# Kernel optimization log

Measured on AMD Instinct MI355X. Metric: run time of the kernel, lower is better.

## Reference

```python
import math
import jax, jax.numpy as jnp
from jax import lax
import numpy as np

D_MODEL = 2048
BATCH = 8
SEQ = 4096
DEPTH = 4

N_MEM = 256
D_MIX = D_MODEL
GROUP_W = D_MIX // 4
GLA_HEADS = 4
GLA_DV = GROUP_W // GLA_HEADS
GLA_DK = GLA_DV // 2
GLA_QK = GLA_HEADS * GLA_DK
GLA_V = GLA_HEADS * GLA_DV
GLA_RANK = 16
GLA_GATE_NORM = 16.0
GLA_CHUNK = 64
FNET_GROUPS = 4
FNET_CH = GROUP_W // FNET_GROUPS
HY_W = GROUP_W
HY_ORDER = 2
HY_BANDS = 16
HY_EMB = 2 * HY_BANDS + 1
HY_FFN = 64
HY_DECAY_SLOW = -math.log(1e-2) / 1.5
HY_DECAY_FAST = -math.log(1e-2) / 0.3
SC_W = GROUP_W
SHORT_W = 3
IN_SPLITS = (GLA_QK, GLA_QK, GLA_V, GLA_V, 2 * GLA_RANK, GROUP_W, 3 * HY_W, 3 * SC_W)
D_IN = 2 * GLA_QK + 2 * GLA_V + 2 * GLA_RANK + GROUP_W + 3 * HY_W + 3 * SC_W
XA_HEADS = 4
XA_HD = D_MODEL // XA_HEADS
D_FF = ((8 * D_MODEL // 3 + 255) // 256) * 256
EPS = 1e-6


def rms_norm(x, g):
    xf = x.astype(jnp.float32)
    y = xf * lax.rsqrt(jnp.mean(xf * xf, axis=-1, keepdims=True) + EPS)
    return (y * g.astype(jnp.float32)).astype(x.dtype)


def short_conv(u, w):
    up = jnp.pad(u, ((0, 0), (1, 1), (0, 0)))
    return up[:, :-2] * w[0] + up[:, 1:-1] * w[1] + up[:, 2:] * w[2]


def gla_direction(q, k, v, gk, strict):
    bsz, seq, heads, dk = q.shape
    dv = v.shape[-1]
    n = seq // GLA_CHUNK
    rs = lambda t: t.reshape(bsz, n, GLA_CHUNK, heads, t.shape[-1])
    q, k, v, gk = rs(q), rs(k), rs(v), rs(gk)
    b = jnp.cumsum(gk, axis=2)
    b_last = b[:, :, -1]
    b_ref = b[:, :, GLA_CHUNK // 2:GLA_CHUNK // 2 + 1]
    scores = jnp.einsum('bnihk,bnjhk->bnhij', q * jnp.exp(b - b_ref), k * jnp.exp(b_ref - b))
    mask = jnp.tril(jnp.ones((GLA_CHUNK, GLA_CHUNK), dtype=bool), k=-1 if strict else 0)
    scores = jnp.where(mask, scores, 0.0)
    o_intra = jnp.einsum('bnhij,bnjhv->bnihv', scores, v)
    u = jnp.einsum('bnchk,bnchv->bnhkv', k * jnp.exp(b_last[:, :, None] - b), v)
    decay = jnp.exp(b_last)

    def step(state, inp):
        d, un = inp
        return state * d[..., None] + un, state

    init = jnp.zeros((bsz, heads, dk, dv), dtype=jnp.float32)
    _, states = lax.scan(step, init, (jnp.moveaxis(decay, 1, 0), jnp.moveaxis(u, 1, 0)))
    states = jnp.moveaxis(states, 0, 1)
    o_inter = jnp.einsum('bnchk,bnhkv->bnchv', q * jnp.exp(b), states)
    return (o_intra + o_inter).reshape(bsz, seq, heads, dv)


def gla_mixer(q, k, v, g, lr, gk_w, gk_b, norm_g):
    f32 = jnp.float32
    bsz, seq, _ = q.shape
    heads = lambda t, d: t.astype(f32).reshape(bsz, seq, GLA_HEADS, d)
    q = heads(q, GLA_DK) * GLA_DK ** -0.5
    k = heads(k, GLA_DK)
    v = heads(v, GLA_DV)
    lr = lr.astype(f32)
    gk_fwd = jax.nn.log_sigmoid(lr[..., :GLA_RANK] @ gk_w[0].astype(f32) + gk_b[0].astype(f32)) / GLA_GATE_NORM
    gk_bwd = jax.nn.log_sigmoid(lr[..., GLA_RANK:] @ gk_w[1].astype(f32) + gk_b[1].astype(f32)) / GLA_GATE_NORM
    gk_fwd = gk_fwd.reshape(bsz, seq, GLA_HEADS, GLA_DK)
    gk_bwd = gk_bwd.reshape(bsz, seq, GLA_HEADS, GLA_DK)
    flip = lambda t: jnp.flip(t, axis=1)
    o = gla_direction(q, k, v, gk_fwd, False) + flip(gla_direction(flip(q), flip(k), flip(v), flip(gk_bwd), True))
    o = rms_norm(o, norm_g) * jax.nn.silu(heads(g, GLA_DV))
    return o.reshape(bsz, seq, GLA_V)


def fnet_mixer(u):
    bsz, seq, _ = u.shape
    uf = u.astype(jnp.float32).reshape(bsz, seq, FNET_GROUPS, FNET_CH)
    return jnp.fft.fftn(uf, axes=(1, 3), norm='ortho').real.reshape(bsz, seq, GROUP_W)


def hyena_position_features(seq):
    pos = jnp.arange(seq, dtype=jnp.float32)
    t = pos / seq
    f = jnp.linspace(1e-4, HY_BANDS - 1, HY_BANDS, dtype=jnp.float32)
    ang = (2.0 * math.pi * t)[:, None] * f[None, :]
    return jnp.concatenate([t[:, None], jnp.cos(ang), -jnp.sin(ang)], axis=-1)


def hyena_filters(feats, w1, b1, w2, b2, w3, freq, decay):
    f32 = jnp.float32
    seq = feats.shape[0]
    freq = freq.astype(f32)
    h = jnp.sin(freq * (feats @ w1.astype(f32) + b1.astype(f32)))
    h = jnp.sin(freq * (h @ w2.astype(f32) + b2.astype(f32)))
    h = h @ w3.astype(f32)
    window = jnp.exp(-feats[:, :1] * jnp.abs(decay.astype(f32).reshape(-1)))
    h = (h * window).reshape(seq, HY_ORDER, 2, HY_W)
    h_fwd, h_bwd = h[:, :, 0], h[:, :, 1]
    two_sided = jnp.concatenate([h_fwd, jnp.zeros_like(h_fwd[:1]), h_bwd[:0:-1]], axis=0)
    return jnp.moveaxis(jnp.fft.rfft(two_sided, axis=0), 1, 0)


def long_conv(z, filt, skip):
    seq = z.shape[1]
    zf = jnp.fft.rfft(z, n=2 * seq, axis=1)
    y = jnp.fft.irfft(zf * filt[None], n=2 * seq, axis=1)[:, :seq]
    return y + z * skip.astype(jnp.float32)


def hyena_mixer(u, conv_w, filt, skip):
    u = short_conv(u, conv_w).astype(jnp.float32)
    v, x1, x2 = jnp.split(u, 3, axis=-1)
    z = x1 * long_conv(v, filt[0], skip[0])
    return x2 * long_conv(z, filt[1], skip[1])


def shortconv_mixer(u, conv_w):
    b, c, h = jnp.split(u, 3, axis=-1)
    return b * short_conv(c * h, conv_w)


def cross_attention(h, mem_n, w_q, w_kv, w_o):
    bsz, seq, _ = h.shape
    n_mem = mem_n.shape[1]
    q = (h @ w_q).reshape(bsz, seq, XA_HEADS, XA_HD)
    k, v = jnp.split(mem_n @ w_kv, 2, axis=-1)
    k = k.reshape(bsz, n_mem, XA_HEADS, XA_HD)
    v = v.reshape(bsz, n_mem, XA_HEADS, XA_HD)
    s = jnp.einsum('bshd,bmhd->bhsm', q, k).astype(jnp.float32) * XA_HD ** -0.5
    p = jax.nn.softmax(s, axis=-1).astype(v.dtype)
    o = jnp.einsum('bhsm,bmhd->bshd', p, v).reshape(bsz, seq, D_MODEL)
    return o @ w_o


def swiglu(h, w_gate_up, w_down):
    gate, up = jnp.split(h @ w_gate_up, 2, axis=-1)
    return (jax.nn.silu(gate) * up) @ w_down


def setup_inputs(seed: int = 0) -> dict:
    key = jax.random.key(seed)
    ks = jax.random.split(key, 32)
    nrm = lambda k, shape, scale: jax.random.normal(k, shape, dtype=jnp.float32) * scale
    gain = lambda k, shape: 1.0 + 0.02 * jax.random.normal(k, shape, dtype=jnp.float32)
    decay_base = jnp.linspace(HY_DECAY_SLOW, HY_DECAY_FAST, HY_W, dtype=jnp.float32)
    return {
        'x': nrm(ks[0], (BATCH, SEQ, D_MODEL), 1.0),
        'mem': nrm(ks[1], (BATCH, N_MEM, D_MODEL), 1.0),
        'norm_g': gain(ks[2], (DEPTH, 3, D_MODEL)),
        'w_in': nrm(ks[3], (DEPTH, D_MODEL, D_IN), D_MODEL ** -0.5),
        'gla_gk_w': nrm(ks[4], (DEPTH, 2, GLA_RANK, GLA_QK), GLA_RANK ** -0.5),
        'gla_gk_b': nrm(ks[5], (DEPTH, 2, GLA_QK), 0.1),
        'gla_norm_g': gain(ks[6], (DEPTH, GLA_DV)),
        'hy_conv_w': nrm(ks[7], (DEPTH, SHORT_W, 3 * HY_W), SHORT_W ** -0.5),
        'hy_ffn_w1': nrm(ks[8], (DEPTH, HY_EMB, HY_FFN), HY_EMB ** -0.5),
        'hy_ffn_b1': nrm(ks[9], (DEPTH, HY_FFN), 0.02),
        'hy_ffn_w2': nrm(ks[10], (DEPTH, HY_FFN, HY_FFN), HY_FFN ** -0.5),
        'hy_ffn_b2': nrm(ks[11], (DEPTH, HY_FFN), 0.02),
        'hy_ffn_w3': nrm(ks[12], (DEPTH, HY_FFN, HY_ORDER * 2 * HY_W), 0.1 * HY_FFN ** -0.5),
        'hy_sin_freq': gain(ks[13], (DEPTH, HY_FFN)),
        'hy_decay': decay_base * gain(ks[14], (DEPTH, HY_ORDER, 2, HY_W)),
        'hy_skip': nrm(ks[15], (DEPTH, HY_ORDER, HY_W), 1.0),
        'sc_conv_w': nrm(ks[16], (DEPTH, SHORT_W, SC_W), SHORT_W ** -0.5),
        'grp_norm_g': gain(ks[17], (DEPTH, 3, GROUP_W)),
        'w_out': nrm(ks[18], (DEPTH, D_MIX, D_MODEL), D_MIX ** -0.5),
        'mem_norm_g': gain(ks[19], (D_MODEL,)),
        'w_xq': nrm(ks[20], (DEPTH, D_MODEL, D_MODEL), D_MODEL ** -0.5),
        'w_xkv': nrm(ks[21], (DEPTH, D_MODEL, 2 * D_MODEL), D_MODEL ** -0.5),
        'w_xo': nrm(ks[22], (DEPTH, D_MODEL, D_MODEL), D_MODEL ** -0.5),
        'w_gate_up': nrm(ks[23], (DEPTH, D_MODEL, 2 * D_FF), D_MODEL ** -0.5),
        'w_down': nrm(ks[24], (DEPTH, D_FF, D_MODEL), D_FF ** -0.5),
        'final_norm_g': gain(ks[25], (D_MODEL,)),
    }


def reference(x, mem, norm_g, w_in, gla_gk_w, gla_gk_b, gla_norm_g, hy_conv_w, hy_ffn_w1, hy_ffn_b1,
              hy_ffn_w2, hy_ffn_b2, hy_ffn_w3, hy_sin_freq, hy_decay, hy_skip, sc_conv_w, grp_norm_g,
              w_out, mem_norm_g, w_xq, w_xkv, w_xo, w_gate_up, w_down, final_norm_g):
    feats = hyena_position_features(x.shape[1])
    mem_n = rms_norm(mem, mem_norm_g)
    split_at = np.cumsum(IN_SPLITS)[:-1].tolist()
    for l in range(DEPTH):
        h = rms_norm(x, norm_g[l, 0])
        q, k, v, g, lr, u_f, u_h, u_s = jnp.split(h @ w_in[l], split_at, axis=-1)
        y_a = gla_mixer(q, k, v, g, lr, gla_gk_w[l], gla_gk_b[l], gla_norm_g[l])
        y_b = rms_norm(fnet_mixer(u_f), grp_norm_g[l, 0])
        filt = hyena_filters(feats, hy_ffn_w1[l], hy_ffn_b1[l], hy_ffn_w2[l], hy_ffn_b2[l],
                             hy_ffn_w3[l], hy_sin_freq[l], hy_decay[l])
        y_c = rms_norm(hyena_mixer(u_h, hy_conv_w[l], filt, hy_skip[l]), grp_norm_g[l, 1])
        y_d = rms_norm(shortconv_mixer(u_s, sc_conv_w[l]), grp_norm_g[l, 2])
        mix = jnp.concatenate([y_a.astype(x.dtype), y_b.astype(x.dtype), y_c.astype(x.dtype), y_d.astype(x.dtype)], axis=-1)
        x = x + mix @ w_out[l]
        x = x + cross_attention(rms_norm(x, norm_g[l, 1]), mem_n, w_xq[l], w_xkv[l], w_xo[l])
        x = x + swiglu(rms_norm(x, norm_g[l, 2]), w_gate_up[l], w_down[l])
    return rms_norm(x, final_norm_g)
```

## Files before the change

### kernel.hip

```cpp
#include <hip/hip_runtime.h>
#include <cstdio>
#include <cstdint>

namespace pg8 {
#define PG8_LAS __attribute__((address_space(3)))
#define PG8_GAS __attribute__((address_space(1)))
typedef unsigned short bf16_t;
typedef short bf16x8 __attribute__((ext_vector_type(8)));
typedef float f32x4 __attribute__((ext_vector_type(4)));
typedef unsigned u32x4 __attribute__((ext_vector_type(4)));
constexpr int BM = 256, BK = 64, HALF = 128, HTB = HALF * BK * 2  , STAGE_BYTES = 8 * HTB, NXCD = 8, WGM = 4;

__host__ __device__ __forceinline__ int lds_byte(int r, int c) { const int st = (r >> 4) * 2 + (c >> 5), rr = r & 15, cc = c & 31, ob = rr * 64 + cc * 2; return st * 1024 + (ob ^ (((ob >> 9) & 1) << 5)); }
__host__ __device__ __forceinline__ void stage_rc(int b, int& R, int& C) { const int st = b / 1024, sb = b % 1024, swz = sb ^ (((sb >> 9) & 1) << 5); R = (st >> 1) * 16 + swz / 64; C = (st & 1) * 32 + (swz % 64) / 2; }
__host__ __device__ __forceinline__ int perm32(int rho) { const int n = rho >> 4, i = rho & 15; return 8 * (i >> 2) + 4 * n + (i & 3); }

struct Unit { size_t aoff, boff; int pm, pn; };
struct Gemm { const bf16_t* A; const bf16_t* Bt; int lda, ldb, K; };

struct TileOrder {
    int nM, nN, nwg, G, c, bdiv, bmul; size_t atile, btile;
    __device__ void init(int nM_, int nN_, int G_, int c_, int lda, int ldb, int bdiv_ = 1 << 30, int bmul_ = 0) { nM = nM_; nN = nN_; nwg = nM * nN; G = G_; c = c_; bdiv = bdiv_; bmul = bmul_; atile = (size_t)BM * lda * 2; btile = (size_t)BM * ldb * 2; }
    __device__ bool next(int i, Unit& u) const {
        const long L = (long)i * G + c; if (L >= nwg) return false;
// ... 562 lines not shown
    const float* w_gu = pin(P, 23) + (size_t)l * DM * 2 * DFF;
    const float* w_dn = pin(P, 24) + (size_t)l * DFF * DM;
    const int gw = bid * NWAVES + wave, NGW = G * NWAVES, gt = bid * NTHR + tid, NGT = G * NTHR;
    LAS float* scr = (LAS float*)(lds + wave * 16384);
    constexpr int I1 = 49 * 32, I2 = 112 * 32, I3 = 64 * 32, I4 = 128 * 32, I5 = 64 * 32, I6 = 352 * 32, I7 = 64 * 88, ITOT = I1 + I2 + I3 + I4 + I5 + I6 + I7;
    auto mk_item = [&](int it) -> TrItem {
        int r = it; TrItem t; t.gain = nullptr; t.sc = 1.f;
        if (r < I1) { const int kb = r / 49, nb = r % 49; t.src = w_in; t.ldsrc = DIN; t.nsrc0 = 32 * nb; t.k0 = 64 * kb; t.dst = WinT; t.lddst = DM; t.nd0 = 32 * nb; t.gain = g0; t.sc = nb < 8 ? 0.125f : 1.f; }
        else if ((r -= I1) < I2) { const int kb = r / 112, nb = r % 112; t.src = w_in; t.ldsrc = DIN; t.nsrc0 = 1568 + 32 * nb; t.k0 = 64 * kb; t.dst = WinT; t.lddst = DM; t.gain = g0; const int cc = 32 * nb;
            t.nd0 = cc < 512 ? PUF + cc : cc < 2048 ? WUH + (cc - 512) : PUS + (cc - 2048); }
        else if ((r -= I2) < I3) { const int kb = r / 64, nb = r % 64; t.src = w_out; t.ldsrc = DM; t.nsrc0 = 32 * nb; t.k0 = 64 * kb; t.dst = WoutT; t.lddst = DM; t.nd0 = 32 * nb; }
        else if ((r -= I3) < I4) { const int kb = r / 128, nb = r % 128; t.src = w_xkv; t.ldsrc = 2 * DM; t.nsrc0 = 32 * nb; t.k0 = 64 * kb; t.dst = WkvT; t.lddst = DM; t.nd0 = 32 * nb; }
        else if ((r -= I4) < I5) { const int kb = r / 64, nb = r % 64; t.src = w_xo; t.ldsrc = DM; t.nsrc0 = 32 * nb; t.k0 = 64 * kb; t.dst = WxoT; t.lddst = DM; t.nd0 = 32 * nb; }
        else if ((r -= I5) < I6) { const int kb = r / 352, nb = r % 352, c0 = 32 * nb; t.src = w_gu; t.ldsrc = 2 * DFF; t.nsrc0 = c0; t.k0 = 64 * kb; t.dst = WguT; t.lddst = DM; t.gain = g2;
            t.nd0 = c0 < DFF ? (c0 / 128) * 256 + (c0 % 128) : ((c0 - DFF) / 128) * 256 + 128 + ((c0 - DFF) % 128); }
        else { r -= I6; const int kb = r / 64, nb = r % 64; t.src = w_dn; t.ldsrc = DM; t.nsrc0 = 32 * nb; t.k0 = 64 * kb; t.dst = WdT; t.lddst = DFF; t.nd0 = 32 * nb; }
        return t; };
    { f32x4 va[8], vb[8]; int it = gw;
      if (it < ITOT) { TrItem ta = mk_item(it); tr_load(ta, va, lane);
          for (;;) { const int itb = it + NGW; const bool hb = itb < ITOT; TrItem tb = ta; if (hb) { tb = mk_item(itb); tr_load(tb, vb, lane); }
              tr_finish(ta, va, scr, lane); if (!hb) break;
              const int ita = itb + NGW; const bool ha = ita < ITOT; if (ha) { ta = mk_item(ita); tr_load(ta, va, lane); }
              tr_finish(tb, vb, scr, lane); if (!ha) break; it = ita; } } }
    for (int i0 = gt; i0 < DM * DM / 8; i0 += 4 * NGT) { f32x4 a[4], b[4]; float sg[4];
#pragma unroll
        for (int j = 0; j < 4; ++j) { const int i1 = i0 + j * NGT, i = i1 < DM * DM / 8 ? i1 : DM * DM / 8 - 1; sg[j] = g1[i >> 8];
            a[j] = *(const GAS f32x4*)(w_xq + (size_t)i * 8); b[j] = *(const GAS f32x4*)(w_xq + (size_t)i * 8 + 4); }
        asm volatile("" ::: "memory");
#pragma unroll
        for (int j = 0; j < 4; ++j) { const int i = i0 + j * NGT; const float s = sg[j] * 0.044194173824159216f;
            v4u o; o.x = pk2(a[j].x * s, a[j].y * s); o.y = pk2(a[j].z * s, a[j].w * s); o.z = pk2(b[j].x * s, b[j].y * s); o.w = pk2(b[j].z * s, b[j].w * s);
            if (i < DM * DM / 8) *(GAS v4u*)(WqB + (size_t)i * 8) = o; } }
    __syncthreads();
    { float* filtT = (float*)(ws + WS_FILT);
      const float* w1 = pin(P, 8) + (size_t)l * 33 * 64; const float* b1 = pin(P, 9) + l * 64; const float* w2 = pin(P, 10) + (size_t)l * 64 * 64; const float* b2 = pin(P, 11) + l * 64;
      const float* w3 = pin(P, 12) + (size_t)l * 64 * 2048; const float* fr = pin(P, 13) + l * 64; const float* dec = pin(P, 14) + (size_t)l * 2048;
      LAS float* ft = (LAS float*)lds; LAS float* h1 = ft + 16 * 34; LAS float* h2 = h1 + 16 * 64;
      LAS float* w1s = h2 + 16 * 64; LAS float* w2s = w1s + 33 * 64;
      for (int i = tid; i < 33 * 64; i += NTHR) w1s[i] = w1[i];
      for (int i = tid; i < 64 * 64; i += NTHR) w2s[i] = w2[i];
      __syncthreads();
      for (int pg = bid; pg < SEQ / 16; pg += G) {
          if (tid < 256) { const int p = tid >> 4, i = tid & 15; const float t = (float)(pg * 16 + p) * (1.0f / SEQ);
              const float f = 1e-4f + (float)i * ((15.0f - 1e-4f) / 15.0f); const float rev = t * f; ft[p * 34 + 1 + i] = __builtin_amdgcn_cosf(rev); ft[p * 34 + 17 + i] = -__builtin_amdgcn_sinf(rev);
              if (i == 0) ft[p * 34] = t; }
          __syncthreads();
#pragma unroll
          for (int e = 0; e < 2; ++e) { const int o = tid + 512 * e, p = o >> 6, j = o & 63; float a = b1[j];
#pragma unroll 11
              for (int i = 0; i < 33; ++i) a += ft[p * 34 + i] * w1s[i * 64 + j];
              h1[p * 64 + j] = __builtin_amdgcn_sinf(fr[j] * a * 0.15915494309189535f); }
          __syncthreads();
#pragma unroll
          for (int e = 0; e < 2; ++e) { const int o = tid + 512 * e, p = o >> 6, j = o & 63; float a = b2[j];
#pragma unroll 16
// ... 353 lines not shown
                *(LAS v2u*)(zbb + (b * HY_PITCH + HY_ZOFF + t0) * 2) = (v2u){zp[g][rq][0], zp[g][rq][1]}; } }
        hy_fill_hr(filtT, 1, c, hrb, tid);
        __syncthreads();
        hy_conv(zbb, hrb, w, lane, acc);
        { int ln = lane; asm volatile("" : "+v"(ln)); const int n = ln & 15, b = n >> 1, il = n & 1, kq = ln >> 4; const float sk = skip[512 + c]; const float a0 = cw[1024 + c], a1 = cw[1536 + 1024 + c], a2 = cw[3072 + 1024 + c];
          const int tb = 32 * (16 * w + il) + 4 * kq; const GAS bf16* xb0 = ur + (size_t)(1024 + c) * MTOK + b * SEQ + tb;
#pragma unroll
          for (int gh = 0; gh < 2; ++gh) { v2u rv[8]; bf16 rl[8], rr[8];
#pragma unroll
            for (int k = 0; k < 8; ++k) { const int off = 64 * (4 * gh + (k >> 1)) + 16 * (k & 1); rv[k] = *(const GAS v2u*)(xb0 + off); rl[k] = xb0[off - 1]; rr[k] = xb0[off + 4]; }
            asm volatile("" ::: "memory");
#pragma unroll
            for (int k = 0; k < 8; ++k) { const int g = 4 * gh + (k >> 1), rq = k & 1, t0 = tb + 64 * g + 16 * rq;
                const v2u xv = hy_conv4_fin(rv[k], rl[k], rr[k], t0, a0, a1, a2);
                const v2u zv = *(const LAS v2u*)(zbb + (b * HY_PITCH + HY_ZOFF + t0) * 2);
                const float z0 = bflo(zv.x), z1 = bfhi(zv.x), z2 = bflo(zv.y), z3 = bfhi(zv.y);
                const float o0 = bflo(xv.x) * (acc[g][rq][0] + z0 * sk), o1 = bfhi(xv.x) * (acc[g][rq][1] + z1 * sk);
                const float o2 = bflo(xv.y) * (acc[g][rq][2] + z2 * sk), o3 = bfhi(xv.y) * (acc[g][rq][3] + z3 * sk);
                *(GAS v2u*)(yT + (size_t)c * MTOK + b * SEQ + t0) = (v2u){pk2(o0, o1), pk2(o2, o3)}; } } }
        __syncthreads();
    }
}
__device__ __forceinline__ void hy_transpose_out(const bf16* yT, const float* gC, bf16* mix, LAS unsigned char* lds, int tid, int lane, int wave, int bid, int G) {
    constexpr int TQ = 516;
    LAS bf16* T = (LAS bf16*)lds;
    const f32x4 g0 = *(const GAS f32x4*)(gC + lane * 8), g1 = *(const GAS f32x4*)(gC + lane * 8 + 4);
    for (int tile = bid; tile < MTOK / 64; tile += G) { const int tok0 = tile * 64;
        v4u rv[8];
#pragma unroll
        for (int pass = 0; pass < 8; ++pass) { const int c = (tid >> 3) + 64 * pass, sg = tid & 7; rv[pass] = *(const GAS v4u*)(yT + (size_t)c * MTOK + tok0 + 8 * sg); }
#pragma unroll
        for (int pass = 0; pass < 8; ++pass) { const int c = (tid >> 3) + 64 * pass, sg = tid & 7; const unsigned w[4] = {rv[pass].x, rv[pass].y, rv[pass].z, rv[pass].w};
#pragma unroll
            for (int e = 0; e < 8; ++e) T[(8 * sg + e) * TQ + c] = (bf16)((e & 1) ? (w[e >> 1] >> 16) : (w[e >> 1] & 0xffffu)); }
        __syncthreads();
#pragma unroll 1
        for (int k = 0; k < 8; ++k) { const int s = wave * 8 + k; float y[8]; float ss = 0.f;
            const v2u ya = *(const LAS v2u*)(T + s * TQ + lane * 8), yb = *(const LAS v2u*)(T + s * TQ + lane * 8 + 4);
            y[0] = bflo(ya.x); y[1] = bfhi(ya.x); y[2] = bflo(ya.y); y[3] = bfhi(ya.y); y[4] = bflo(yb.x); y[5] = bfhi(yb.x); y[6] = bflo(yb.y); y[7] = bfhi(yb.y);
#pragma unroll
            for (int e = 0; e < 8; ++e) ss += y[e] * y[e];
            const float rstd = rsqrtf(wave_sum(ss) * (1.f / 512.f) + EPS);
            v4u o; o.x = pk2(y[0] * rstd * g0.x, y[1] * rstd * g0.y); o.y = pk2(y[2] * rstd * g0.z, y[3] * rstd * g0.w);
            o.z = pk2(y[4] * rstd * g1.x, y[5] * rstd * g1.y); o.w = pk2(y[6] * rstd * g1.z, y[7] * rstd * g1.w);
            *(GAS v4u*)(mix + (size_t)(tok0 + s) * DM + 1024 + lane * 8) = o; }
        __syncthreads();
    }
}

__device__ __forceinline__ void phase_c_misc(const Params& P, unsigned char* ws, float* xres, int l, LAS unsigned char* lds, int tid, int lane, int wave, int bid, int G) {
    const bf16* proj = (const bf16*)(ws + WS_PROJ); bf16* mix = (bf16*)(ws + WS_MIX);
    { const bf16* FU2 = (const bf16*)(ws + WS_FU2); bf16* FE = (bf16*)(ws + WS_FE); bf16* FO = (bf16*)(ws + WS_FO); float* Y2K = (float*)(ws + WS_Y2K);
      const int gw = bid * NWAVES + wave, NGW = G * NWAVES;
      for (int col = gw; col < 4096; col += NGW) { const bf16* ur = FU2 + (size_t)col * 8192; const bf16* ui = ur + 4096; float alt = 0.f;
          v4u fa[4], fc[4], fma_[4], fmc[4]; bf16 fr0[4], fi0[4];
#pragma unroll
          for (int j = 0; j < 4; ++j) { const int t0 = 8 * (lane + 64 * j);
              fa[j] = *(const GAS v4u*)(ur + t0); fc[j] = *(const GAS v4u*)(ui + t0);
              fma_[j] = *(const GAS v4u*)(ur + 4096 - t0 - 8); fmc[j] = *(const GAS v4u*)(ui + 4096 - t0 - 8);
              fr0[j] = ur[t0 ? 4096 - t0 : 0]; fi0[j] = ui[t0 ? 4096 - t0 : 0]; }
          asm volatile("" ::: "memory");
#pragma unroll
          for (int j = 0; j < 4; ++j) { const int t0 = 8 * (lane + 64 * j);
              const v4u a = fa[j], c = fc[j], ma = fma_[j], mc = fmc[j]; const float m0r = t0 ? bf2f(fr0[j]) : 0.f, m0i = t0 ? bf2f(fi0[j]) : 0.f;
              float er[8], oi[8];
              const unsigned aw[4] = {a.x, a.y, a.z, a.w}, cw[4] = {c.x, c.y, c.z, c.w}, maw[4] = {ma.x, ma.y, ma.z, ma.w}, mcw[4] = {mc.x, mc.y, mc.z, mc.w};
#pragma unroll
              for (int e = 0; e < 8; ++e) { const float xr = (e & 1) ? bfhi(aw[e >> 1]) : bflo(aw[e >> 1]), xi = (e & 1) ? bfhi(cw[e >> 1]) : bflo(cw[e >> 1]);
                  float mr, mi; if (e == 0) { mr = m0r; mi = m0i; } else { const int q = 8 - e; mr = (q & 1) ? bfhi(maw[q >> 1]) : bflo(maw[q >> 1]); mi = (q & 1) ? bfhi(mcw[q >> 1]) : bflo(mcw[q >> 1]); }
                  er[e] = xr + mr; oi[e] = (t0 + e) ? xi - mi : 0.f; alt += (e & 1) ? -er[e] : er[e]; }
              v4u oe, oo; oe.x = pk2(er[0], er[1]); oe.y = pk2(er[2], er[3]); oe.z = pk2(er[4], er[5]); oe.w = pk2(er[6], er[7]);
              oo.x = pk2(oi[0], oi[1]); oo.y = pk2(oi[2], oi[3]); oo.z = pk2(oi[4], oi[5]); oo.w = pk2(oi[6], oi[7]);
              *(GAS v4u*)(FE + (size_t)col * FK1 + t0) = oe; *(GAS v4u*)(FO + (size_t)col * 2048 + t0) = oo; }
          const float e2k = bf2f(ur[2048]);
          if (lane < 16) { v4u z = (v4u){0u, 0u, 0u, 0u}; if (lane == 0) z.x = f2bf(e2k); *(GAS v4u*)(FE + (size_t)col * FK1 + 2048 + 8 * lane) = z; }
          alt = wave_sum(alt) + e2k;
          if (lane == 0) Y2K[col] = alt * 0.001381067932f; } }
    { const float* cw = pin(P, 16) + (size_t)l * 3 * 512; const float* gD = pin(P, 17) + (size_t)(l * 3 + 2) * 512;
      const int gw = bid * NWAVES + wave, NGW = G * NWAVES, c0 = lane * 8;
      float w0[8], w1[8], w2[8], gd[8];
#pragma unroll
      for (int e = 0; e < 8; ++e) { w0[e] = cw[c0 + e]; w1[e] = cw[512 + c0 + e]; w2[e] = cw[1024 + c0 + e]; gd[e] = gD[c0 + e]; }
      for (int tk0 = gw; tk0 < MTOK; tk0 += 2 * NGW) {
          v4u vb[2], vc[2], vh[2], vcm[2], vhm[2], vcp[2], vhp[2];
#pragma unroll
          for (int h = 0; h < 2; ++h) { const int tk = tk0 + h * NGW, token = tk < MTOK ? tk : MTOK - 1, t = token & (SEQ - 1);
              const bf16* p = proj + (size_t)token * NPROJ + PUS + c0; const int om = t > 0 ? -NPROJ : 0, op = t < SEQ - 1 ? NPROJ : 0;
              vb[h] = *(const GAS v4u*)p; vc[h] = *(const GAS v4u*)(p + 512); vh[h] = *(const GAS v4u*)(p + 1024);
              vcm[h] = *(const GAS v4u*)(p + 512 + om); vhm[h] = *(const GAS v4u*)(p + 1024 + om); vcp[h] = *(const GAS v4u*)(p + 512 + op); vhp[h] = *(const GAS v4u*)(p + 1024 + op); }
#pragma unroll
          for (int h = 0; h < 2; ++h) { const int token = tk0 + h * NGW, t = token & (SEQ - 1); const float km = t > 0 ? 1.f : 0.f, kp = t < SEQ - 1 ? 1.f : 0.f;
              float y[8]; float ss = 0.f;
#pragma unroll
              for (int e2 = 0; e2 < 4; ++e2) {
                  const float a0 = km * w0[2 * e2] * bflo(vcm[h][e2]) * bflo(vhm[h][e2]) + w1[2 * e2] * bflo(vc[h][e2]) * bflo(vh[h][e2]) + kp * w2[2 * e2] * bflo(vcp[h][e2]) * bflo(vhp[h][e2]);
                  const float a1 = km * w0[2 * e2 + 1] * bfhi(vcm[h][e2]) * bfhi(vhm[h][e2]) + w1[2 * e2 + 1] * bfhi(vc[h][e2]) * bfhi(vh[h][e2]) + kp * w2[2 * e2 + 1] * bfhi(vcp[h][e2]) * bfhi(vhp[h][e2]);
                  y[2 * e2] = bflo(vb[h][e2]) * a0; y[2 * e2 + 1] = bfhi(vb[h][e2]) * a1; ss += y[2 * e2] * y[2 * e2] + y[2 * e2 + 1] * y[2 * e2 + 1]; }
              const float rstd = rsqrtf(wave_sum(ss) * (1.f / 512.f) + EPS);
              v4u o; o.x = pk2(y[0] * rstd * gd[0], y[1] * rstd * gd[1]); o.y = pk2(y[2] * rstd * gd[2], y[3] * rstd * gd[3]); o.z = pk2(y[4] * rstd * gd[4], y[5] * rstd * gd[5]); o.w = pk2(y[6] * rstd * gd[6], y[7] * rstd * gd[7]);
              if (token < MTOK) *(GAS v4u*)(mix + (size_t)token * DM + 1536 + c0) = o; } } }
    __syncthreads();
    gla_g1(proj, pin(P, 4) + (size_t)l * 2 * 16 * 256, pin(P, 5) + (size_t)l * 512, (bf16*)(ws + WS_GU), (float*)(ws + WS_GD), lds, tid, lane, wave, bid, G);
}

__device__ __forceinline__ void phase_d(const Params& P, unsigned char* ws, float* xres, int l, LAS unsigned char* lds, int tid, int lane, int wave, int bid, int G) {
    if (!(P.pad1 & 2)) gla_g3((const bf16*)(ws + WS_PROJ), pin(P, 4) + (size_t)l * 2 * 16 * 256, pin(P, 5) + (size_t)l * 512, pin(P, 6) + (size_t)l * 128, (const bf16*)(ws + WS_GS), (bf16*)(ws + WS_MIX), lds, tid, lane, wave, bid, G);
}
__device__ __forceinline__ void phase_e(const Params& P, unsigned char* ws, float* xres, int l, LAS unsigned char* lds, int tid, int lane, int wave, int bid, int G) {
    hy_transpose_out((const bf16*)(ws + WS_YT), pin(P, 17) + (size_t)(l * 3 + 1) * 512, (bf16*)(ws + WS_MIX), lds, tid, lane, wave, bid, G);
    { const float* FY = (const float*)(ws + WS_FY); const float* gB = pin(P, 17) + (size_t)(l * 3 + 0) * 512; bf16* mix = (bf16*)(ws + WS_MIX);
      const int gw = bid * NWAVES + wave, NGW = G * NWAVES;
      const f32x4 g0 = *(const GAS f32x4*)(gB + lane * 8), g1 = *(const GAS f32x4*)(gB + lane * 8 + 4);
      const float* Y2K = (const float*)(ws + WS_Y2K);
      for (int it0 = gw; it0 < MTOK; it0 += 2 * NGW) {
          f32x4 a0[2], a1[2], c0[2], c1[2];
#pragma unroll
          for (int h = 0; h < 2; ++h) { const int i2 = it0 + h * NGW, it = i2 < MTOK ? i2 : MTOK - 1, b = it >> 12, sp = it & (SEQ - 1);
              const int sf = sp < 2048 ? sp : 4096 - sp, sfc = sf > 2047 ? 2047 : sf;
              const float* src = FY + (size_t)sfc * 4096 + b * 512 + lane * 8; const float* srb = src + (size_t)2048 * 4096;
              a0[h] = *(const GAS f32x4*)src; a1[h] = *(const GAS f32x4*)srb; c0[h] = *(const GAS f32x4*)(src + 4); c1[h] = *(const GAS f32x4*)(srb + 4); }
#pragma unroll
          for (int h = 0; h < 2; ++h) { const int it = it0 + h * NGW, b = it >> 12, sp = it & (SEQ - 1); const float sg = sp < 2048 ? 1.f : -1.f;
              f32x4 a = a0[h] + a1[h] * sg, c = c0[h] + c1[h] * sg;
              if (sp == 2048) { a = *(const GAS f32x4*)(Y2K + (b & 7) * 512 + lane * 8); c = *(const GAS f32x4*)(Y2K + (b & 7) * 512 + lane * 8 + 4); }
              const float ss = (a.x * a.x + a.y * a.y) + (a.z * a.z + a.w * a.w) + (c.x * c.x + c.y * c.y) + (c.z * c.z + c.w * c.w);
              const float rstd = rsqrtf(wave_sum(ss) * (1.f / 512.f) + EPS);
              v4u o; o.x = pk2(a.x * rstd * g0.x, a.y * rstd * g0.y); o.y = pk2(a.z * rstd * g0.z, a.w * rstd * g0.w); o.z = pk2(c.x * rstd * g1.x, c.y * rstd * g1.y); o.w = pk2(c.z * rstd * g1.z, c.w * rstd * g1.w);
              if (it < MTOK) *(GAS v4u*)(mix + (size_t)it * DM + 512 + lane * 8) = o; } } }
}
__device__ __forceinline__ void phase_softmax(const float* sc, bf16* Pm, int lane, int wave, int bid, int G) {
    const int gw = bid * NWAVES + wave, NGW = G * NWAVES;
    for (int it = gw; it < MTOK * 4; it += NGW) {
        const f32x4 v = *((const GAS f32x4*)(sc + (size_t)it * 256) + lane);
        const float m = wave_max(fmaxf(fmaxf(v.x, v.y), fmaxf(v.z, v.w)));
        const float e0 = __expf(v.x - m), e1 = __expf(v.y - m), e2 = __expf(v.z - m), e3 = __expf(v.w - m);
        const float inv = 1.0f / wave_sum((e0 + e1) + (e2 + e3));
        v2u w; w.x = pk2(e0 * inv, e1 * inv); w.y = pk2(e2 * inv, e3 * inv);
        *((GAS v2u*)(Pm + (size_t)it * 256) + lane) = w;
    }
}

#ifndef EPIRES_XB
#define EPIRES_XB (GAS bf16*)xb
#endif
#ifndef GEMM_ALIGN
#define GEMM_ALIGN false
// ... 27 lines not shown
        if (s0 + NPH <= lo || s0 >= hi) return;
        if (IN(s0 + 0)) { LOCALS(); phase_a(P, ws, xres, l, lds, tid, lane, wave, bid, G); SEAM(s0 + 0); }
        if (IN(s0 + 1)) { LOCALS();
            { pg8::Gemm g{xb, (const bf16*)(ws + WS_WIN), DM, DM, DM}; pg8::TileOrder S; S.init(MTOK / 256, NPROJ / 256, G, bid, DM, DM);
            pg8::EpiBf16 E{(GAS bf16*)proj, NPROJ, build_rstd(S, (const float*)(ws + WS_RSS), (LAS float*)(lds + LDSCTL_OFF + 1024 + 8192), tid)}; pg8::gemm_phase<pg8::EpiBf16, pg8::TileOrder, GEMM_ALIGN, GEMM_SP2>(lds + RING_OFF, g, S, E, tid);
            }
            { pg8::Gemm g{(const bf16*)(ws + WS_MEMN), (const bf16*)(ws + WS_WKV), DM, DM, DM}; pg8::TileOrder S; S.init(NB * NMEM / 256, 2 * DM / 256, G, (bid + G / 2) % G, DM, DM);
            pg8::EpiBf16 E{(GAS bf16*)(ws + WS_KVB), 2 * DM, pg8::RstdTab{nullptr, nullptr, -1, -1, -1, -1}}; pg8::gemm_phase<pg8::EpiBf16, pg8::TileOrder, GEMM_ALIGN, GEMM_SP2>(lds + RING_OFF, g, S, E, tid); }
            { pg8::Gemm g{(const bf16*)(ws + WS_WIN) + (size_t)WUH * DM, xb, DM, DM, DM}; pg8::TileOrder S; S.init(1536 / 256, MTOK / 256, G, bid, DM, DM);
              pg8::EpiBf16T E{(GAS bf16*)(ws + WS_UT), MTOK, build_rstd<pg8::TileOrder, true>(S, (const float*)(ws + WS_RSS), (LAS float*)(lds + LDSCTL_OFF + 1024 + 8192), tid)};
              pg8::gemm_phase<pg8::EpiBf16T, pg8::TileOrder, GEMM_ALIGN, GEMM_SP2>(lds + RING_OFF, g, S, E, tid); }
            SEAM(s0 + 1); }
        if (IN(s0 + 2)) { LOCALS();
            { pg8::Gemm g{(const bf16*)(ws + WS_KVB), (const bf16*)(ws + WS_WQB), 2 * DM, DM, 512}; pg8::PairOrder<0> S{G, bid};
            pg8::EpiBf16 E{(GAS bf16*)(ws + WS_MT), DM, pg8::RstdTab{nullptr, nullptr, -1, -1, -1, -1}}; pg8::gemm_phase<pg8::EpiBf16, pg8::PairOrder<0>, GEMM_ALIGN, GEMM_SP2>(lds + RING_OFF, g, S, E, tid); }
            { pg8::Gemm g{(const bf16*)(ws + WS_WXO), (const bf16*)(ws + WS_KVB), DM, 2 * DM, 512}; pg8::PairOrder<1> S{G, bid};
            pg8::EpiBf16 E{(GAS bf16*)(ws + WS_VWO), 1024, pg8::RstdTab{nullptr, nullptr, -1, -1, -1, -1}}; pg8::gemm_phase<pg8::EpiBf16, pg8::PairOrder<1>, GEMM_ALIGN, GEMM_SP2>(lds + RING_OFF, g, S, E, tid); }
            { pg8::Gemm g{(const bf16*)(ws + WS_A1), proj, 256, NPROJ, 256}; pg8::FnetAOrder S{G, bid};
            pg8::EpiFnetA E{(GAS bf16*)(ws + WS_FU2)}; pg8::gemm_phase<pg8::EpiFnetA, pg8::FnetAOrder, GEMM_ALIGN, GEMM_SP2>(lds + RING_OFF, g, S, E, tid); }
            SEAM(s0 + 2); }
        if (IN(s0 + 3)) { LOCALS(); phase_c_misc(P, ws, xres, l, lds, tid, lane, wave, bid, G); SEAM(s0 + 3); }
        if (IN(s0 + 4)) { LOCALS();
            { pg8::Gemm g{(const bf16*)(ws + WS_C2), (const bf16*)(ws + WS_FE), FK1, FK1, FK1}; pg8::TileOrder S; S.init(8, 16, G, bid, FK1, FK1);
              pg8::EpiF32 E{(GAS float*)(ws + WS_FY), 4096}; pg8::gemm_phase<pg8::EpiF32, pg8::TileOrder, GEMM_ALIGN, GEMM_SP2>(lds + RING_OFF, g, S, E, tid); }
            { pg8::Gemm g{(const bf16*)(ws + WS_S2), (const bf16*)(ws + WS_FO), 2048, 2048, 2048}; pg8::TileOrder S; S.init(8, 16, G, (bid + G / 2) % G, 2048, 2048);
              pg8::EpiF32 E{(GAS float*)(ws + WS_FY) + (size_t)2048 * 4096, 4096}; pg8::gemm_phase<pg8::EpiF32, pg8::TileOrder, GEMM_ALIGN, GEMM_SP2>(lds + RING_OFF, g, S, E, tid); }
            gla_g2((const bf16*)(ws + WS_GU), (const float*)(ws + WS_GD), (bf16*)(ws + WS_GS), tid, bid, G);
            __syncthreads();
            hy_toeplitz_phase((const bf16*)(ws + WS_UT), pin(P, 7) + (size_t)l * 3 * 1536, (const float*)(ws + WS_FILT), pin(P, 15) + (size_t)l * 1024, (bf16*)(ws + WS_YT), lds, tid, lane, wave, bid, G);
            SEAM(s0 + 4); }
        if (IN(s0 + 5)) { LOCALS(); phase_d(P, ws, xres, l, lds, tid, lane, wave, bid, G); __syncthreads(); phase_e(P, ws, xres, l, lds, tid, lane, wave, bid, G); SEAM(s0 + 5); }
        if (IN(s0 + 6)) { LOCALS();
            pg8::Gemm g{mix, (const bf16*)(ws + WS_WOUT), DM, DM, DM}; pg8::TileOrder S; S.init(MTOK / 256, DM / 256, G, bid, DM, DM);
            pg8::EpiRes E{l == 0 ? (const GAS float*)pin(P, 0) : (const GAS float*)nullptr, DM, (GAS bf16*)xb, (GAS float*)(ws + WS_RSS)}; pg8::gemm_phase<pg8::EpiRes, pg8::TileOrder, GEMM_ALIGN, GEMM_SP2>(lds + RING_OFF, g, S, E, tid);
            SEAM(s0 + 6); }
        if (IN(s0 + 7)) { LOCALS();
            pg8::Gemm g{xb, (const bf16*)(ws + WS_MT), DM, DM, DM}; pg8::TileOrder S; S.init(MTOK / 256, 4, G, bid, DM, DM, 16, 4);
            pg8::EpiSoftmax E{(GAS bf16*)mix, 1024, (LAS float*)(lds + LDSCTL_OFF + 1024), (LAS float*)(lds + LDSCTL_OFF + 1024 + 4096), build_rstd(S, (const float*)(ws + WS_RSS), (LAS float*)(lds + LDSCTL_OFF + 1024 + 8192), tid)}; pg8::gemm_phase<pg8::EpiSoftmax, pg8::TileOrder, true, GEMM_SP2>(lds + RING_OFF, g, S, E, tid);
            SEAM(s0 + 7); }
        if (IN(s0 + 8)) { LOCALS();
            pg8::Gemm g{mix, (const bf16*)(ws + WS_VWO), 1024, 1024, 1024}; pg8::TileOrder S; S.init(MTOK / 256, DM / 256, G, bid, 1024, 1024, 16, 8);
            pg8::EpiRes E{(const GAS float*)nullptr, DM, (GAS bf16*)xb, (GAS float*)(ws + WS_RSS)}; pg8::gemm_phase<pg8::EpiRes, pg8::TileOrder, GEMM_ALIGN, GEMM_SP2>(lds + RING_OFF, g, S, E, tid);
            SEAM(s0 + 8); }
        if (IN(s0 + 9)) { LOCALS();
            pg8::Gemm g{xb, (const bf16*)(ws + WS_WGU), DM, DM, DM}; pg8::TileOrder S; S.init(MTOK / 256, 2 * DFF / 256, G, bid, DM, DM);
            pg8::EpiSwiglu E{(GAS bf16*)proj, DFF, build_rstd(S, (const float*)(ws + WS_RSS), (LAS float*)(lds + LDSCTL_OFF + 1024 + 8192), tid)}; pg8::gemm_phase<pg8::EpiSwiglu, pg8::TileOrder, GEMM_ALIGN, GEMM_SP2>(lds + RING_OFF, g, S, E, tid);
            SEAM(s0 + 9); }
        if (IN(s0 + 10)) { LOCALS();
            pg8::Gemm g{proj, (const bf16*)(ws + WS_WD), DFF, DFF, DFF}; pg8::TileOrder S; S.init(MTOK / 256, DM / 256, G, bid, DFF, DFF);
            pg8::EpiRes E{(const GAS float*)nullptr, DM, (GAS bf16*)xb, (GAS float*)(ws + WS_RSS)}; pg8::gemm_phase<pg8::EpiRes, pg8::TileOrder, GEMM_ALIGN, GEMM_SP2>(lds + RING_OFF, g, S, E, tid);
            SEAM(s0 + 10); }
    }
__global__ void __launch_bounds__(NTHR, 2) fwd_kernel(Params P) {
    extern __shared__ __attribute__((aligned(16))) unsigned char lds_raw[];
    LAS unsigned char* lds = (LAS unsigned char*)lds_raw; LAS unsigned char* const lds0 = lds;
    const int tid = threadIdx.x, lane = tid & 63, wave = __builtin_amdgcn_readfirstlane(tid >> 6), bid = blockIdx.x, G = gridDim.x;
    volatile LAS unsigned* MISC = (volatile LAS unsigned*)(lds + MISC_OFF);
    for (int u = tid; u < (LDS_BYTES - LDSCTL_OFF) / 4; u += NTHR) ((LAS unsigned*)(lds + LDSCTL_OFF))[u] = 0u;
    __syncthreads();
    unsigned char* ws = P.ws;
    XcdBarrier bar = xcd_barrier_post((unsigned*)(ws + WS_CTL) + CW_BAR + P.pad0 * XCD_BAR_WORDS, MISC + 8, tid);
    const int lo = P.step_lo, hi = P.step_hi;
    const int wave0 = wave, bid0 = bid, G0 = G; unsigned char* const ws0 = ws; float* const out0 = P.out;
    layer_body<0>(P, bar, lo, hi, wave0, bid0, G0, ws0, out0, lds0);
    layer_body<1>(P, bar, lo, hi, wave0, bid0, G0, ws0, out0, lds0);
    layer_body<2>(P, bar, lo, hi, wave0, bid0, G0, ws0, out0, lds0);
    layer_body<3>(P, bar, lo, hi, wave0, bid0, G0, ws0, out0, lds0);
    if (IN(NL * NPH)) { LOCALS(); const int gw = bid * NWAVES + wave, NGW = G * NWAVES;
        const float* gfin = pin(P, 25); f32x4 gg[4][2];
#pragma unroll
        for (int j = 0; j < 4; ++j) { const int c0 = (64 * j + lane) * 8; gg[j][0] = *(const GAS f32x4*)(gfin + c0); gg[j][1] = *(const GAS f32x4*)(gfin + c0 + 4); }
        for (int m0 = gw; m0 < MTOK; m0 += 2 * NGW) { v4u r[2][4];
#pragma unroll
            for (int h = 0; h < 2; ++h) { const int m1 = m0 + h * NGW, m = m1 < MTOK ? m1 : MTOK - 1; const GAS v4u* xr = (const GAS v4u*)(xb + (size_t)m * DM) + lane;
#pragma unroll
                for (int j = 0; j < 4; ++j) r[h][j] = xr[64 * j]; }
            asm volatile("" ::: "memory");
#pragma unroll
            for (int h = 0; h < 2; ++h) { const int m = m0 + h * NGW; float v[4][8]; float ss = 0.f;
#pragma unroll
                for (int j = 0; j < 4; ++j) { const v4u q = r[h][j]; v[j][0] = bflo(q.x); v[j][1] = bfhi(q.x); v[j][2] = bflo(q.y); v[j][3] = bfhi(q.y); v[j][4] = bflo(q.z); v[j][5] = bfhi(q.z); v[j][6] = bflo(q.w); v[j][7] = bfhi(q.w);
#pragma unroll
                    for (int e = 0; e < 8; ++e) ss += v[j][e] * v[j][e]; }
                const float rstd = rsqrtf(wave_sum(ss) * (1.f / DM) + EPS);
                if (m < MTOK) { float* orow = xres + (size_t)m * DM;
#pragma unroll
                    for (int j = 0; j < 4; ++j) { const int c0 = (64 * j + lane) * 8; const f32x4 g0 = gg[j][0], g1 = gg[j][1];
                        *(GAS f32x4*)(orow + c0) = (f32x4){v[j][0] * rstd * g0.x, v[j][1] * rstd * g0.y, v[j][2] * rstd * g0.z, v[j][3] * rstd * g0.w};
                        *(GAS f32x4*)(orow + c0 + 4) = (f32x4){v[j][4] * rstd * g1.x, v[j][5] * rstd * g1.y, v[j][6] * rstd * g1.z, v[j][7] * rstd * g1.w}; } } } } }
#undef IN
#undef SEAM
}

#ifndef MK_SPLIT
#define MK_SPLIT 0
#endif
extern "C" void kernel_launch(void* const* d_in, const int* in_sizes, int n_in, void* d_out, int out_size, void* d_ws, size_t ws_size, hipStream_t stream) {
    static int grid = 0;
    if (grid == 0) {
        if (n_in != 26 || in_sizes[0] != MTOK * DM || out_size != MTOK * DM || ws_size < WS_END) { fprintf(stderr, "kernel_launch: unexpected shapes (n_in %d, in0 %d, out %d, ws %zu); nothing launched\n", n_in, n_in > 0 ? in_sizes[0] : -1, out_size, ws_size); grid = -1; return; }
        int dev = 0, cus = 0, per_cu = 0;
        if (hipGetDevice(&dev) != hipSuccess || hipDeviceGetAttribute(&cus, hipDeviceAttributeMultiprocessorCount, dev) != hipSuccess) { grid = -1; return; }
        if (hipFuncSetAttribute((const void*)fwd_kernel, hipFuncAttributeMaxDynamicSharedMemorySize, LDS_BYTES) != hipSuccess) { fprintf(stderr, "kernel_launch: hipFuncSetAttribute failed\n"); grid = -1; return; }
        if (hipOccupancyMaxActiveBlocksPerMultiprocessor(&per_cu, (const void*)fwd_kernel, NTHR, LDS_BYTES) != hipSuccess || per_cu < 1) { fprintf(stderr, "kernel_launch: occupancy query says %d\n", per_cu); }
        (void)hipGetLastError();
        grid = cus;
    }
    if (grid < 0) return;
    if (hipMemsetAsync((char*)d_ws + WS_CTL, 0, CTL_ZERO_BYTES, stream) != hipSuccess) return;
    Params p{};
    for (int i = 0; i < 26; ++i) p.in[i] = (const float*)d_in[i];
    p.out = (float*)d_out; p.ws = (unsigned char*)d_ws;
// ... 17 lines not shown
```

Measured before the change: 15.07 ms.

## Store FFT GEMM outputs as bf16 and simplify several gather and normalize loops

The two FNet GEMMs now write their FY output in bf16 instead of fp32, and phase_e reads and decodes bf16, halving that intermediate's traffic. Several hand-batched load loops are collapsed into simpler per-iteration loads: the w_xq scaling, the FNet spectrum gather and the final RMSNorm, which now calls a `final_norm_row` helper. The Hyena transpose-out switches to a different LDS layout with word-sized stores and strided reads, and reloads the gain inside the loop. In exchange, FY loses precision, and dropping the explicit load batching may reduce memory-level parallelism.

```diff
diff --git a/kernel.hip b/kernel.hip
--- a/kernel.hip
+++ b/kernel.hip
@@ -608,15 +608,10 @@
               tr_finish(ta, va, scr, lane); if (!hb) break;
               const int ita = itb + NGW; const bool ha = ita < ITOT; if (ha) { ta = mk_item(ita); tr_load(ta, va, lane); }
               tr_finish(tb, vb, scr, lane); if (!ha) break; it = ita; } } }
-    for (int i0 = gt; i0 < DM * DM / 8; i0 += 4 * NGT) { f32x4 a[4], b[4]; float sg[4];
-#pragma unroll
-        for (int j = 0; j < 4; ++j) { const int i1 = i0 + j * NGT, i = i1 < DM * DM / 8 ? i1 : DM * DM / 8 - 1; sg[j] = g1[i >> 8];
-            a[j] = *(const GAS f32x4*)(w_xq + (size_t)i * 8); b[j] = *(const GAS f32x4*)(w_xq + (size_t)i * 8 + 4); }
-        asm volatile("" ::: "memory");
-#pragma unroll
-        for (int j = 0; j < 4; ++j) { const int i = i0 + j * NGT; const float s = sg[j] * 0.044194173824159216f;
-            v4u o; o.x = pk2(a[j].x * s, a[j].y * s); o.y = pk2(a[j].z * s, a[j].w * s); o.z = pk2(b[j].x * s, b[j].y * s); o.w = pk2(b[j].z * s, b[j].w * s);
-            if (i < DM * DM / 8) *(GAS v4u*)(WqB + (size_t)i * 8) = o; } }
+    for (int i = gt; i < DM * DM / 8; i += NGT) { const int k = i >> 8; const float s = g1[k] * 0.044194173824159216f;
+        const f32x4 a = *(const GAS f32x4*)(w_xq + (size_t)i * 8), b = *(const GAS f32x4*)(w_xq + (size_t)i * 8 + 4);
+        v4u o; o.x = pk2(a.x * s, a.y * s); o.y = pk2(a.z * s, a.w * s); o.z = pk2(b.x * s, b.y * s); o.w = pk2(b.z * s, b.w * s);
+        *(GAS v4u*)(WqB + (size_t)i * 8) = o; }
     __syncthreads();
     { float* filtT = (float*)(ws + WS_FILT);
       const float* w1 = pin(P, 8) + (size_t)l * 33 * 64; const float* b1 = pin(P, 9) + l * 64; const float* w2 = pin(P, 10) + (size_t)l * 64 * 64; const float* b2 = pin(P, 11) + l * 64;
@@ -1016,25 +1011,20 @@
     }
 }
 __device__ __forceinline__ void hy_transpose_out(const bf16* yT, const float* gC, bf16* mix, LAS unsigned char* lds, int tid, int lane, int wave, int bid, int G) {
-    constexpr int TQ = 516;
+    constexpr int TP = 66;
     LAS bf16* T = (LAS bf16*)lds;
-    const f32x4 g0 = *(const GAS f32x4*)(gC + lane * 8), g1 = *(const GAS f32x4*)(gC + lane * 8 + 4);
     for (int tile = bid; tile < MTOK / 64; tile += G) { const int tok0 = tile * 64;
-        v4u rv[8];
-#pragma unroll
-        for (int pass = 0; pass < 8; ++pass) { const int c = (tid >> 3) + 64 * pass, sg = tid & 7; rv[pass] = *(const GAS v4u*)(yT + (size_t)c * MTOK + tok0 + 8 * sg); }
-#pragma unroll
-        for (int pass = 0; pass < 8; ++pass) { const int c = (tid >> 3) + 64 * pass, sg = tid & 7; const unsigned w[4] = {rv[pass].x, rv[pass].y, rv[pass].z, rv[pass].w};
-#pragma unroll
-            for (int e = 0; e < 8; ++e) T[(8 * sg + e) * TQ + c] = (bf16)((e & 1) ? (w[e >> 1] >> 16) : (w[e >> 1] & 0xffffu)); }
+#pragma unroll
+        for (int pass = 0; pass < 8; ++pass) { const int c = (tid >> 3) + 64 * pass, sg = tid & 7;
+            const v4u v = *(const GAS v4u*)(yT + (size_t)c * MTOK + tok0 + 8 * sg);
+            LAS unsigned* d = (LAS unsigned*)(T + c * TP + 8 * sg); d[0] = v.x; d[1] = v.y; d[2] = v.z; d[3] = v.w; }
         __syncthreads();
 #pragma unroll 1
         for (int k = 0; k < 8; ++k) { const int s = wave * 8 + k; float y[8]; float ss = 0.f;
-            const v2u ya = *(const LAS v2u*)(T + s * TQ + lane * 8), yb = *(const LAS v2u*)(T + s * TQ + lane * 8 + 4);
-            y[0] = bflo(ya.x); y[1] = bfhi(ya.x); y[2] = bflo(ya.y); y[3] = bfhi(ya.y); y[4] = bflo(yb.x); y[5] = bfhi(yb.x); y[6] = bflo(yb.y); y[7] = bfhi(yb.y);
-#pragma unroll
-            for (int e = 0; e < 8; ++e) ss += y[e] * y[e];
+#pragma unroll
+            for (int e = 0; e < 8; ++e) { y[e] = bf2f(T[(lane * 8 + e) * TP + s]); ss += y[e] * y[e]; }
             const float rstd = rsqrtf(wave_sum(ss) * (1.f / 512.f) + EPS);
+            const f32x4 g0 = *(const GAS f32x4*)(gC + lane * 8), g1 = *(const GAS f32x4*)(gC + lane * 8 + 4);
             v4u o; o.x = pk2(y[0] * rstd * g0.x, y[1] * rstd * g0.y); o.y = pk2(y[2] * rstd * g0.z, y[3] * rstd * g0.w);
             o.z = pk2(y[4] * rstd * g1.x, y[5] * rstd * g1.y); o.w = pk2(y[6] * rstd * g1.z, y[7] * rstd * g1.w);
             *(GAS v4u*)(mix + (size_t)(tok0 + s) * DM + 1024 + lane * 8) = o; }
@@ -1047,16 +1037,11 @@
     { const bf16* FU2 = (const bf16*)(ws + WS_FU2); bf16* FE = (bf16*)(ws + WS_FE); bf16* FO = (bf16*)(ws + WS_FO); float* Y2K = (float*)(ws + WS_Y2K);
       const int gw = bid * NWAVES + wave, NGW = G * NWAVES;
       for (int col = gw; col < 4096; col += NGW) { const bf16* ur = FU2 + (size_t)col * 8192; const bf16* ui = ur + 4096; float alt = 0.f;
-          v4u fa[4], fc[4], fma_[4], fmc[4]; bf16 fr0[4], fi0[4];
 #pragma unroll
           for (int j = 0; j < 4; ++j) { const int t0 = 8 * (lane + 64 * j);
-              fa[j] = *(const GAS v4u*)(ur + t0); fc[j] = *(const GAS v4u*)(ui + t0);
-              fma_[j] = *(const GAS v4u*)(ur + 4096 - t0 - 8); fmc[j] = *(const GAS v4u*)(ui + 4096 - t0 - 8);
-              fr0[j] = ur[t0 ? 4096 - t0 : 0]; fi0[j] = ui[t0 ? 4096 - t0 : 0]; }
-          asm volatile("" ::: "memory");
-#pragma unroll
-          for (int j = 0; j < 4; ++j) { const int t0 = 8 * (lane + 64 * j);
-              const v4u a = fa[j], c = fc[j], ma = fma_[j], mc = fmc[j]; const float m0r = t0 ? bf2f(fr0[j]) : 0.f, m0i = t0 ? bf2f(fi0[j]) : 0.f;
+              const v4u a = *(const GAS v4u*)(ur + t0), c = *(const GAS v4u*)(ui + t0);
+              const v4u ma = *(const GAS v4u*)(ur + 4096 - t0 - 8), mc = *(const GAS v4u*)(ui + 4096 - t0 - 8);
+              const float m0rr = bf2f(ur[t0 ? 4096 - t0 : 0]), m0ir = bf2f(ui[t0 ? 4096 - t0 : 0]); const float m0r = t0 ? m0rr : 0.f, m0i = t0 ? m0ir : 0.f;
               float er[8], oi[8];
               const unsigned aw[4] = {a.x, a.y, a.z, a.w}, cw[4] = {c.x, c.y, c.z, c.w}, maw[4] = {ma.x, ma.y, ma.z, ma.w}, mcw[4] = {mc.x, mc.y, mc.z, mc.w};
 #pragma unroll
@@ -1102,20 +1087,21 @@
 }
 __device__ __forceinline__ void phase_e(const Params& P, unsigned char* ws, float* xres, int l, LAS unsigned char* lds, int tid, int lane, int wave, int bid, int G) {
     hy_transpose_out((const bf16*)(ws + WS_YT), pin(P, 17) + (size_t)(l * 3 + 1) * 512, (bf16*)(ws + WS_MIX), lds, tid, lane, wave, bid, G);
-    { const float* FY = (const float*)(ws + WS_FY); const float* gB = pin(P, 17) + (size_t)(l * 3 + 0) * 512; bf16* mix = (bf16*)(ws + WS_MIX);
+    { const bf16* FY = (const bf16*)(ws + WS_FY); const float* gB = pin(P, 17) + (size_t)(l * 3 + 0) * 512; bf16* mix = (bf16*)(ws + WS_MIX);
       const int gw = bid * NWAVES + wave, NGW = G * NWAVES;
       const f32x4 g0 = *(const GAS f32x4*)(gB + lane * 8), g1 = *(const GAS f32x4*)(gB + lane * 8 + 4);
       const float* Y2K = (const float*)(ws + WS_Y2K);
       for (int it0 = gw; it0 < MTOK; it0 += 2 * NGW) {
-          f32x4 a0[2], a1[2], c0[2], c1[2];
+          v4u ya[2], yb[2];
 #pragma unroll
           for (int h = 0; h < 2; ++h) { const int i2 = it0 + h * NGW, it = i2 < MTOK ? i2 : MTOK - 1, b = it >> 12, sp = it & (SEQ - 1);
               const int sf = sp < 2048 ? sp : 4096 - sp, sfc = sf > 2047 ? 2047 : sf;
-              const float* src = FY + (size_t)sfc * 4096 + b * 512 + lane * 8; const float* srb = src + (size_t)2048 * 4096;
-              a0[h] = *(const GAS f32x4*)src; a1[h] = *(const GAS f32x4*)srb; c0[h] = *(const GAS f32x4*)(src + 4); c1[h] = *(const GAS f32x4*)(srb + 4); }
+              const bf16* src = FY + (size_t)sfc * 4096 + b * 512 + lane * 8; const bf16* srb = src + (size_t)2048 * 4096;
+              ya[h] = *(const GAS v4u*)src; yb[h] = *(const GAS v4u*)srb; }
 #pragma unroll
           for (int h = 0; h < 2; ++h) { const int it = it0 + h * NGW, b = it >> 12, sp = it & (SEQ - 1); const float sg = sp < 2048 ? 1.f : -1.f;
-              f32x4 a = a0[h] + a1[h] * sg, c = c0[h] + c1[h] * sg;
+              f32x4 a = (f32x4){bflo(ya[h].x), bfhi(ya[h].x), bflo(ya[h].y), bfhi(ya[h].y)} + (f32x4){bflo(yb[h].x), bfhi(yb[h].x), bflo(yb[h].y), bfhi(yb[h].y)} * sg;
+              f32x4 c = (f32x4){bflo(ya[h].z), bfhi(ya[h].z), bflo(ya[h].w), bfhi(ya[h].w)} + (f32x4){bflo(yb[h].z), bfhi(yb[h].z), bflo(yb[h].w), bfhi(yb[h].w)} * sg;
               if (sp == 2048) { a = *(const GAS f32x4*)(Y2K + (b & 7) * 512 + lane * 8); c = *(const GAS f32x4*)(Y2K + (b & 7) * 512 + lane * 8 + 4); }
               const float ss = (a.x * a.x + a.y * a.y) + (a.z * a.z + a.w * a.w) + (c.x * c.x + c.y * c.y) + (c.z * c.z + c.w * c.w);
               const float rstd = rsqrtf(wave_sum(ss) * (1.f / 512.f) + EPS);
@@ -1189,9 +1175,9 @@
         if (IN(s0 + 3)) { LOCALS(); phase_c_misc(P, ws, xres, l, lds, tid, lane, wave, bid, G); SEAM(s0 + 3); }
         if (IN(s0 + 4)) { LOCALS();
             { pg8::Gemm g{(const bf16*)(ws + WS_C2), (const bf16*)(ws + WS_FE), FK1, FK1, FK1}; pg8::TileOrder S; S.init(8, 16, G, bid, FK1, FK1);
-              pg8::EpiF32 E{(GAS float*)(ws + WS_FY), 4096}; pg8::gemm_phase<pg8::EpiF32, pg8::TileOrder, GEMM_ALIGN, GEMM_SP2>(lds + RING_OFF, g, S, E, tid); }
+              pg8::EpiBf16 E{(GAS bf16*)(ws + WS_FY), 4096, pg8::RstdTab{nullptr, nullptr, -1, -1, -1, -1}}; pg8::gemm_phase<pg8::EpiBf16, pg8::TileOrder, GEMM_ALIGN, GEMM_SP2>(lds + RING_OFF, g, S, E, tid); }
             { pg8::Gemm g{(const bf16*)(ws + WS_S2), (const bf16*)(ws + WS_FO), 2048, 2048, 2048}; pg8::TileOrder S; S.init(8, 16, G, (bid + G / 2) % G, 2048, 2048);
-              pg8::EpiF32 E{(GAS float*)(ws + WS_FY) + (size_t)2048 * 4096, 4096}; pg8::gemm_phase<pg8::EpiF32, pg8::TileOrder, GEMM_ALIGN, GEMM_SP2>(lds + RING_OFF, g, S, E, tid); }
+              pg8::EpiBf16 E{(GAS bf16*)(ws + WS_FY) + (size_t)2048 * 4096, 4096, pg8::RstdTab{nullptr, nullptr, -1, -1, -1, -1}}; pg8::gemm_phase<pg8::EpiBf16, pg8::TileOrder, GEMM_ALIGN, GEMM_SP2>(lds + RING_OFF, g, S, E, tid); }
             gla_g2((const bf16*)(ws + WS_GU), (const float*)(ws + WS_GD), (bf16*)(ws + WS_GS), tid, bid, G);
             __syncthreads();
             hy_toeplitz_phase((const bf16*)(ws + WS_UT), pin(P, 7) + (size_t)l * 3 * 1536, (const float*)(ws + WS_FILT), pin(P, 15) + (size_t)l * 1024, (bf16*)(ws + WS_YT), lds, tid, lane, wave, bid, G);
@@ -1234,27 +1220,7 @@
     layer_body<2>(P, bar, lo, hi, wave0, bid0, G0, ws0, out0, lds0);
     layer_body<3>(P, bar, lo, hi, wave0, bid0, G0, ws0, out0, lds0);
     if (IN(NL * NPH)) { LOCALS(); const int gw = bid * NWAVES + wave, NGW = G * NWAVES;
-        const float* gfin = pin(P, 25); f32x4 gg[4][2];
-#pragma unroll
-        for (int j = 0; j < 4; ++j) { const int c0 = (64 * j + lane) * 8; gg[j][0] = *(const GAS f32x4*)(gfin + c0); gg[j][1] = *(const GAS f32x4*)(gfin + c0 + 4); }
-        for (int m0 = gw; m0 < MTOK; m0 += 2 * NGW) { v4u r[2][4];
-#pragma unroll
-            for (int h = 0; h < 2; ++h) { const int m1 = m0 + h * NGW, m = m1 < MTOK ? m1 : MTOK - 1; const GAS v4u* xr = (const GAS v4u*)(xb + (size_t)m * DM) + lane;
-#pragma unroll
-                for (int j = 0; j < 4; ++j) r[h][j] = xr[64 * j]; }
-            asm volatile("" ::: "memory");
-#pragma unroll
-            for (int h = 0; h < 2; ++h) { const int m = m0 + h * NGW; float v[4][8]; float ss = 0.f;
-#pragma unroll
-                for (int j = 0; j < 4; ++j) { const v4u q = r[h][j]; v[j][0] = bflo(q.x); v[j][1] = bfhi(q.x); v[j][2] = bflo(q.y); v[j][3] = bfhi(q.y); v[j][4] = bflo(q.z); v[j][5] = bfhi(q.z); v[j][6] = bflo(q.w); v[j][7] = bfhi(q.w);
-#pragma unroll
-                    for (int e = 0; e < 8; ++e) ss += v[j][e] * v[j][e]; }
-                const float rstd = rsqrtf(wave_sum(ss) * (1.f / DM) + EPS);
-                if (m < MTOK) { float* orow = xres + (size_t)m * DM;
-#pragma unroll
-                    for (int j = 0; j < 4; ++j) { const int c0 = (64 * j + lane) * 8; const f32x4 g0 = gg[j][0], g1 = gg[j][1];
-                        *(GAS f32x4*)(orow + c0) = (f32x4){v[j][0] * rstd * g0.x, v[j][1] * rstd * g0.y, v[j][2] * rstd * g0.z, v[j][3] * rstd * g0.w};
-                        *(GAS f32x4*)(orow + c0 + 4) = (f32x4){v[j][4] * rstd * g1.x, v[j][5] * rstd * g1.y, v[j][6] * rstd * g1.z, v[j][7] * rstd * g1.w}; } } } } }
+        for (int m = gw; m < MTOK; m += NGW) final_norm_row(xb + (size_t)m * DM, xres + (size_t)m * DM, pin(P, 25), lane); }
 #undef IN
 #undef SEAM
 }
```

Result: no change. 14.94 ms (-0.9%).
